# Optimization experiments

Hardware: AMD Instinct MI355X
Metric: run time of the kernel (lower is better)

## Reference

```python
"""Hybrid chunk-causal streaming-encoder layer with parallel head groups.

Each layer: pre-RMSNorm -> ONE combined input projection whose columns are
partitioned between two head groups -> group A: sparse attention over keys
chosen by a lightweight token indexer (DSA style) ; group B: multi-head latent
attention with low-rank compressed KV and a decoupled rotary key (DeepSeek-V3
style) -> each group output multiplied by its own SiLU gate path (Mamba-style
widening) -> concatenation over head groups -> ONE output projection ->
residual add.

Inputs : x (BATCH, SEQ, D_MODEL) float32 plus per-layer stacked parameters.
Output : (BATCH, SEQ, D_MODEL) float32.
All mixing is chunk-causal with CHUNK = 64: query t may read key s iff
s < (t // CHUNK + 1) * CHUNK.
"""
import jax, jax.numpy as jnp
from jax import lax
import numpy as np

D_MODEL = 1024
BATCH = 16
SEQ = 2048
DEPTH = 1

CHUNK = 64
ROPE_THETA = 10000.0
RMS_EPS = 1e-6
NEG_INF = -1e30

A_HEADS = 8
A_HEAD_DIM = 64
A_WIDTH = A_HEADS * A_HEAD_DIM
IDX_HEADS = 8
IDX_DIM = 64
IDX_ROPE_DIM = 32
TOPK_MAX = 256
SPARSE_Q_BLOCK = 32

B_HEADS = 8
B_NOPE_DIM = 64
B_ROPE_DIM = 32
B_QK_DIM = B_NOPE_DIM + B_ROPE_DIM
B_V_DIM = 64
B_WIDTH = B_HEADS * B_V_DIM
Q_LORA = 384
KV_LORA = 256
DENSE_Q_BLOCK = 128

D_MIX = A_WIDTH + B_WIDTH
IN_SPLITS = (A_WIDTH, A_WIDTH, A_WIDTH, A_WIDTH, IDX_HEADS * IDX_DIM, IDX_DIM, IDX_HEADS,
             Q_LORA, KV_LORA, B_ROPE_DIM, B_WIDTH)
D_IN = 4 * A_WIDTH + IDX_HEADS * IDX_DIM + IDX_DIM + IDX_HEADS + Q_LORA + KV_LORA + B_ROPE_DIM + B_WIDTH


def rms_norm(x, g):
    xf = x.astype(jnp.float32)
    y = xf * lax.rsqrt(jnp.mean(xf * xf, axis=-1, keepdims=True) + RMS_EPS)
    return (y * g.astype(jnp.float32)).astype(x.dtype)


def rope(x, pos):
    d = x.shape[-1]
    half = d // 2
    freqs = jnp.power(ROPE_THETA, -jnp.arange(half, dtype=jnp.float32) * 2.0 / d)
    ang = pos.astype(jnp.float32)[:, None] * freqs[None, :]
    cos = jnp.cos(ang)[None, :, None, :]
    sin = jnp.sin(ang)[None, :, None, :]
    xf = x.astype(jnp.float32)
    x1, x2 = xf[..., :half], xf[..., half:]
    return jnp.concatenate([x1 * cos - x2 * sin, x2 * cos + x1 * sin], axis=-1).astype(x.dtype)


def chunk_limit(pos):
    return (pos // CHUNK + 1) * CHUNK


def indexer_sparse_attention(q, k, v, q_idx, k_idx, w_idx, pos):
    """q,k,v (B,S,H,dh); q_idx (B,S,Hi,Di); k_idx (B,S,Di); w_idx (B,S,Hi).
    Indexer I[t,s] = sum_h w[t,h] relu(q_idx[t,h].k_idx[s]); each query keeps the
    top-k admissible keys and attends over the gathered keys/values."""
    B, S, H, dh = q.shape
    topk = min(TOPK_MAX, S // 4)
    nblk = S // SPARSE_Q_BLOCK
    key_pos = jnp.arange(S, dtype=jnp.int32)
    idx_scale = (IDX_DIM * IDX_HEADS) ** -0.5
    att_scale = dh ** -0.5

    def to_blocks(a):
        return jnp.moveaxis(a.reshape(B, nblk, SPARSE_Q_BLOCK, *a.shape[2:]), 1, 0)

    def block(args):
        qb, qib, wb, pb = args
        limit = chunk_limit(pb)
        rel = jax.nn.relu(jnp.einsum('bqhd,bsd->bqhs', qib, k_idx).astype(jnp.float32))
        score = jnp.einsum('bqhs,bqh->bqs', rel, wb.astype(jnp.float32)) * idx_scale
        admissible = key_pos[None, :] < limit[:, None]
        score = jnp.where(admissible[None], score, NEG_INF)
        _, sel = lax.top_k(score, topk)
        valid = sel < limit[None, :, None]
        k_sel = jax.vmap(lambda kb, ib: kb[ib])(k, sel)
        v_sel = jax.vmap(lambda vb, ib: vb[ib])(v, sel)
        logits = jnp.einsum('bqhd,bqkhd->bhqk', qb, k_sel).astype(jnp.float32) * att_scale
        logits = jnp.where(valid[:, None], logits, NEG_INF)
        p = jax.nn.softmax(logits, axis=-1).astype(v.dtype)
        return jnp.einsum('bhqk,bqkhd->bqhd', p, v_sel)

    out = lax.map(block, (to_blocks(q), to_blocks(q_idx), to_blocks(w_idx),
                          pos.reshape(nblk, SPARSE_Q_BLOCK)))
    return jnp.moveaxis(out, 0, 1).reshape(B, S, H, dh)


def chunk_causal_attention(q, k, v, pos):
    """q,k (B,S,H,dq); v (B,S,H,dv); block-causal chunk mask, 128-query blocks."""
    B, S, H, dq = q.shape
    dv = v.shape[-1]
    nblk = S // DENSE_Q_BLOCK
    scale = dq ** -0.5

    def block(args):
        qb, pb = args
        logits = jnp.einsum('bqhd,bshd->bhqs', qb, k).astype(jnp.float32) * scale
        mask = pos[None, :] < chunk_limit(pb)[:, None]
        logits = jnp.where(mask[None, None], logits, NEG_INF)
        p = jax.nn.softmax(logits, axis=-1).astype(v.dtype)
        return jnp.einsum('bhqs,bshd->bqhd', p, v)

    qbl = jnp.moveaxis(q.reshape(B, nblk, DENSE_Q_BLOCK, H, dq), 1, 0)
    out = lax.map(block, (qbl, pos.reshape(nblk, DENSE_Q_BLOCK)))
    return jnp.moveaxis(out, 0, 1).reshape(B, S, H, dv)


def setup_inputs(seed: int = 0) -> dict:
    key = jax.random.key(seed)
    ks = jax.random.split(key, 12)
    f32 = jnp.float32

    def gain(k, n):
        return 1.0 + 0.02 * jax.random.normal(k, (DEPTH, n), f32)

    x = jax.random.normal(ks[0], (BATCH, SEQ, D_MODEL), f32)
    norm_gain = gain(ks[1], D_MODEL)
    w_in = jax.random.normal(ks[2], (DEPTH, D_MODEL, D_IN), f32) * D_MODEL ** -0.5
    a_q_norm = gain(ks[3], A_HEAD_DIM)
    a_k_norm = gain(ks[4], A_HEAD_DIM)
    b_q_latent_norm = gain(ks[5], Q_LORA)
    b_kv_latent_norm = gain(ks[6], KV_LORA)
    w_uq = jax.random.normal(ks[7], (DEPTH, Q_LORA, B_HEADS * B_QK_DIM), f32) * Q_LORA ** -0.5
    w_ukv = jax.random.normal(ks[8], (DEPTH, KV_LORA, B_HEADS * (B_NOPE_DIM + B_V_DIM)), f32) * KV_LORA ** -0.5
    b_q_norm = gain(ks[9], B_QK_DIM)
    b_k_norm = gain(ks[10], B_QK_DIM)
    w_out = jax.random.normal(ks[11], (DEPTH, D_MIX, D_MODEL), f32) * D_MIX ** -0.5
    return {"x": x, "norm_gain": norm_gain, "w_in": w_in, "a_q_norm": a_q_norm,
            "a_k_norm": a_k_norm, "b_q_latent_norm": b_q_latent_norm,
            "b_kv_latent_norm": b_kv_latent_norm, "w_uq": w_uq, "w_ukv": w_ukv,
            "b_q_norm": b_q_norm, "b_k_norm": b_k_norm, "w_out": w_out}


def reference(x, norm_gain, w_in, a_q_norm, a_k_norm, b_q_latent_norm, b_kv_latent_norm,
              w_uq, w_ukv, b_q_norm, b_k_norm, w_out):
    B, S, _ = x.shape
    pos = jnp.arange(S, dtype=jnp.int32)
    offsets = [int(o) for o in np.cumsum(IN_SPLITS)[:-1]]
    h = x
    for l in range(DEPTH):
        xn = rms_norm(h, norm_gain[l])
        proj = xn @ w_in[l]
        (q_a, k_a, v_a, g_a, q_i, k_i, w_i,
         c_q, c_kv, k_rope, g_b) = jnp.split(proj, offsets, axis=-1)

        q_a = rope(rms_norm(q_a.reshape(B, S, A_HEADS, A_HEAD_DIM), a_q_norm[l]), pos)
        k_a = rope(rms_norm(k_a.reshape(B, S, A_HEADS, A_HEAD_DIM), a_k_norm[l]), pos)
        v_a = v_a.reshape(B, S, A_HEADS, A_HEAD_DIM)
        q_i = q_i.reshape(B, S, IDX_HEADS, IDX_DIM)
        q_i = jnp.concatenate([rope(q_i[..., :IDX_ROPE_DIM], pos), q_i[..., IDX_ROPE_DIM:]], axis=-1)
        k_i = k_i[:, :, None, :]
        k_i = jnp.concatenate([rope(k_i[..., :IDX_ROPE_DIM], pos), k_i[..., IDX_ROPE_DIM:]], axis=-1)[:, :, 0, :]
        o_a = indexer_sparse_attention(q_a, k_a, v_a, q_i, k_i, w_i, pos)

        q_b = (rms_norm(c_q, b_q_latent_norm[l]) @ w_uq[l]).reshape(B, S, B_HEADS, B_QK_DIM)
        kv = (rms_norm(c_kv, b_kv_latent_norm[l]) @ w_ukv[l]).reshape(B, S, B_HEADS, B_NOPE_DIM + B_V_DIM)
        k_nope, v_b = kv[..., :B_NOPE_DIM], kv[..., B_NOPE_DIM:]
        k_rope_h = jnp.broadcast_to(k_rope[:, :, None, :], (B, S, B_HEADS, B_ROPE_DIM))
        k_b = jnp.concatenate([k_nope, k_rope_h], axis=-1)
        q_b = rms_norm(q_b, b_q_norm[l])
        k_b = rms_norm(k_b, b_k_norm[l])
        q_b = jnp.concatenate([q_b[..., :B_NOPE_DIM], rope(q_b[..., B_NOPE_DIM:], pos)], axis=-1)
        k_b = jnp.concatenate([k_b[..., :B_NOPE_DIM], rope(k_b[..., B_NOPE_DIM:], pos)], axis=-1)
        o_b = chunk_causal_attention(q_b, k_b, v_b, pos)

        mixed = jnp.concatenate([o_a.reshape(B, S, A_WIDTH) * jax.nn.silu(g_a),
                                 o_b.reshape(B, S, B_WIDTH) * jax.nn.silu(g_b)], axis=-1)
        h = h + mixed @ w_out[l]
    return h
```

## Files before the change

kernel.hip:

```cpp
#include <hip/hip_runtime.h>
#include <cstdint>
#include <cstdio>

constexpr int BATCH = 16, SEQ = 2048, DMODEL = 1024, MTOK = BATCH * SEQ;
constexpr int NP = 3840;
constexpr int C_QA = 0, C_KA = 512, C_VA = 1024, C_GA = 1536, C_QI = 2048, C_GB = 2560, C_CQ = 3072, C_CKV = 3456, C_KI = 3712, C_KR = 3776, C_WI = 3808;
constexpr int D_IN_OLD = 3816;
constexpr float RMS_EPS = 1e-6f;
constexpr float LOG2E = 1.4426950408889634f;
constexpr float C2A = 0.125f * LOG2E;
constexpr float C2B = 0.10206207261596575f * LOG2E;

constexpr size_t MiB = 1u << 20;
constexpr size_t WS_CTL = 0;
constexpr size_t WS_WIN = 2 * MiB;
constexpr size_t WS_WUQ = 10 * MiB;
constexpr size_t WS_WUKV = 11 * MiB;
constexpr size_t WS_WOUT = 12 * MiB;
constexpr size_t WS_ROPE = 14 * MiB;
constexpr size_t WS_GAINS = 15 * MiB;
constexpr size_t WS_XN = 16 * MiB;
constexpr size_t WS_MIXED = WS_XN;
constexpr size_t WS_PROJ = 80 * MiB;
constexpr size_t WS_QB = 320 * MiB;
// ... 265 lines not shown
}
__device__ __forceinline__ int wukv_phys2src(int n) {
    const int t = n >> 8, p = n & 255, bj = p >> 7, wcc = (p >> 5) & 3, i = p & 31;
    return 128 * (2 * t + (wcc >> 1)) + 64 * (wcc & 1) + 32 * bj + i;
}
__device__ __forceinline__ void wtrans_tile(LAS float* t, const float* __restrict__ W, int K, int Nold, bf16* __restrict__ WT, int n0, int k0, int mode, const float* __restrict__ gain, int tid) {
    __syncthreads();
    for (int i = tid; i < 4096; i += 512) { const int kk = i >> 6, nn = i & 63; const int n = n0 + nn; const int src = (mode == 1) ? win_phys2src(n) : (mode == 2) ? wukv_phys2src(n) : n;
        float v = (src >= 0) ? W[(size_t)(k0 + kk) * Nold + src] : 0.f; if (gain) v *= gain[k0 + kk];
        t[kk * 65 + nn] = v; }
    __syncthreads();
    for (int i = tid; i < 4096; i += 512) { const int nn = i >> 6, kk = i & 63; WT[(size_t)(n0 + nn) * K + k0 + kk] = (bf16)f2bf(t[kk * 65 + nn]); }
}

__device__ __forceinline__ float wave_sum(float v) {
#pragma unroll
    for (int o = 1; o < 64; o <<= 1) v += __shfl_xor(v, o);
    return v;
}
__device__ __forceinline__ void rmsnorm_x_row(const float* __restrict__ x, const float* __restrict__ g, bf16* __restrict__ xn, int row, int lane) {
    const f32x4_t* xr = (const f32x4_t*)(x + (size_t)row * DMODEL) + lane;
    const f32x4_t* gr = (const f32x4_t*)g + lane;
    f32x4_t v[4]; float s = 0.f;
#pragma unroll
    for (int j = 0; j < 4; ++j) { v[j] = xr[64 * j]; s += (v[j].x * v[j].x + v[j].y * v[j].y) + (v[j].z * v[j].z + v[j].w * v[j].w); }
    const float rs = 1.0f / sqrtf(wave_sum(s) * (1.0f / DMODEL) + RMS_EPS);
    u32x2_t* o = (u32x2_t*)(xn + (size_t)row * DMODEL) + lane;
#pragma unroll
    for (int j = 0; j < 4; ++j) { const f32x4_t gg = gr[64 * j]; u32x2_t w; w.x = pk2(v[j].x * rs * gg.x, v[j].y * rs * gg.y); w.y = pk2(v[j].z * rs * gg.z, v[j].w * rs * gg.w); o[64 * j] = w; }
}


namespace pg8 {
__device__ __forceinline__ float silu_f(float g) { return g / (1.0f + __expf(-g)); }
__device__ __forceinline__ float dot4(const f32x4 a) { return (a[0] * a[0] + a[1] * a[1]) + (a[2] * a[2] + a[3] * a[3]); }
__device__ __forceinline__ u32x4 pack8(const f32x4 a, const f32x4 b) { u32x4 w; w.x = cvt_pk_bf16(a[0], a[1]); w.y = cvt_pk_bf16(a[2], a[3]); w.z = cvt_pk_bf16(b[0], b[1]); w.w = cvt_pk_bf16(b[2], b[3]); return w; }
typedef unsigned u32x2 __attribute__((ext_vector_type(2)));
__device__ __forceinline__ u32x2 pack4(const f32x4 a) { u32x2 w; w.x = cvt_pk_bf16(a[0], a[1]); w.y = cvt_pk_bf16(a[2], a[3]); return w; }

struct EpiProj {
    static constexpr bool PERM = true, AFTER_DRAIN = false;
    bf16_t* P; float* ssq; const float* aq_g; const float* ak_g; const float* rc; const float* rs;
    __device__ __forceinline__ void operator()(const f32x4 (&acc)[2][2][4][2], const Unit& u, int wr, int wc, int fr, int fq) const {
        asm volatile("" : "+v"(fr), "+v"(fq));
        const int tile = u.pn; const int row0 = u.pm * BM + wr * 64 + fr;
        if (tile < 4) {
            const bool isk = tile >= 2; const float* g = isk ? ak_g : aq_g; const float sc = isk ? 1.0f : C2A;
            const int colbase = (isk ? C_KA : C_QA) + 64 * (4 * (tile & 1) + wc) + 8 * fq;
            const f32x4 g1a = *(const f32x4*)(g + 8 * fq), g1b = *(const f32x4*)(g + 8 * fq + 4), g2a = *(const f32x4*)(g + 32 + 8 * fq), g2b = *(const f32x4*)(g + 36 + 8 * fq);
#pragma unroll
            for (int ai = 0; ai < 2; ++ai)
#pragma unroll
                for (int m = 0; m < 4; ++m) {
                    const int row = row0 + ai * HALF + m * 16, pos = row & (SEQ - 1);
                    const f32x4 x1a = acc[ai][0][m][0], x1b = acc[ai][0][m][1], x2a = acc[ai][1][m][0], x2b = acc[ai][1][m][1];
                    float ss = (dot4(x1a) + dot4(x1b)) + (dot4(x2a) + dot4(x2b));
                    ss += __shfl_xor(ss, 16); ss += __shfl_xor(ss, 32);
                    const float rn = sc / sqrtf(ss * (1.0f / 64.0f) + RMS_EPS);
                    const float* cp = rc + pos * 32 + 8 * fq; const float* sp = rs + pos * 32 + 8 * fq;
                    const f32x4 ca = *(const f32x4*)cp, cb = *(const f32x4*)(cp + 4), sa = *(const f32x4*)sp, sb = *(const f32x4*)(sp + 4);
                    const f32x4 a0 = x1a * rn * g1a, a1 = x1b * rn * g1b, b0 = x2a * rn * g2a, b1 = x2b * rn * g2b;
                    bf16_t* dst = P + (size_t)row * NP + colbase;
                    *(u32x4*)dst = pack8(a0 * ca - b0 * sa, a1 * cb - b1 * sb);
                    *(u32x4*)(dst + 32) = pack8(b0 * ca + a0 * sa, b1 * cb + a1 * sb);
                }
        } else if (tile == 8 || tile == 9) {
            const int colbase = C_QI + 64 * (4 * (tile - 8) + wc);
#pragma unroll
            for (int ai = 0; ai < 2; ++ai)
#pragma unroll
                for (int m = 0; m < 4; ++m) {
                    const int row = row0 + ai * HALF + m * 16, pos = row & (SEQ - 1);
                    const float* cp = rc + pos * 32 + 8 * fq; const float* sp = rs + pos * 32 + 8 * fq;
                    const f32x4 c0 = *(const f32x4*)cp, c1 = *(const f32x4*)(cp + 4), s0 = *(const f32x4*)sp, s1 = *(const f32x4*)(sp + 4);
                    const f32x4 c = (f32x4){c0[0], c0[2], c1[0], c1[2]}, s = (f32x4){s0[0], s0[2], s1[0], s1[2]};
                    const f32x4 x1 = acc[ai][0][m][0], x2 = acc[ai][0][m][1];
                    bf16_t* dst = P + (size_t)row * NP + colbase;
                    *(u32x2*)(dst + 4 * fq) = pack4(x1 * c - x2 * s);
                    *(u32x2*)(dst + 16 + 4 * fq) = pack4(x2 * c + x1 * s);
                    *(u32x4*)(dst + 32 + 8 * fq) = pack8(acc[ai][1][m][0], acc[ai][1][m][1]);
                }
        } else if (tile == 14) {
#pragma unroll
            for (int ai = 0; ai < 2; ++ai)
#pragma unroll
                for (int m = 0; m < 4; ++m) {
                    const int row = row0 + ai * HALF + m * 16, pos = row & (SEQ - 1);
                    bf16_t* dst = P + (size_t)row * NP + tile * BM;
                    float ss = dot4(acc[ai][0][m][0]) + dot4(acc[ai][0][m][1]);
                    ss += __shfl_xor(ss, 16); ss += __shfl_xor(ss, 32);
                    if (fq == 0) ssq[(size_t)row * 24 + 16 + wc] = ss;
                    *(u32x4*)(dst + 32 * wc + 8 * fq) = pack8(acc[ai][0][m][0], acc[ai][0][m][1]);
                    if (wc == 0) {
                        const float* cp = rc + pos * 32 + 8 * fq; const float* sp = rs + pos * 32 + 8 * fq;
                        const f32x4 c0 = *(const f32x4*)cp, c1 = *(const f32x4*)(cp + 4), s0 = *(const f32x4*)sp, s1 = *(const f32x4*)(sp + 4);
                        const f32x4 c = (f32x4){c0[0], c0[2], c1[0], c1[2]}, s = (f32x4){s0[0], s0[2], s1[0], s1[2]};
                        const f32x4 x1 = acc[ai][1][m][0], x2 = acc[ai][1][m][1];
                        *(u32x2*)(dst + HALF + 4 * fq) = pack4(x1 * c - x2 * s);
                        *(u32x2*)(dst + HALF + 16 + 4 * fq) = pack4(x2 * c + x1 * s);
                    } else {
                        *(u32x4*)(dst + HALF + 32 * wc + 8 * fq) = pack8(acc[ai][1][m][0], acc[ai][1][m][1]);
                    }
                }
        } else {
            const bool gate = (tile == 6 || tile == 7 || tile == 10 || tile == 11), lat = (tile >= 12);
#pragma unroll
            for (int ai = 0; ai < 2; ++ai)
#pragma unroll
                for (int m = 0; m < 4; ++m) {
                    const int row = row0 + ai * HALF + m * 16;
                    bf16_t* dst = P + (size_t)row * NP + tile * BM + 32 * wc + 8 * fq;
#pragma unroll
                    for (int bj = 0; bj < 2; ++bj) {
                        f32x4 v0 = acc[ai][bj][m][0], v1 = acc[ai][bj][m][1];
                        if (lat) { float ss = dot4(v0) + dot4(v1); ss += __shfl_xor(ss, 16); ss += __shfl_xor(ss, 32);
                            if (fq == 0) ssq[(size_t)row * 24 + (tile == 12 ? 4 * bj : 8 + 4 * bj) + wc] = ss; }
                        if (gate) { v0 = (f32x4){silu_f(v0[0]), silu_f(v0[1]), silu_f(v0[2]), silu_f(v0[3])}; v1 = (f32x4){silu_f(v1[0]), silu_f(v1[1]), silu_f(v1[2]), silu_f(v1[3])}; }
                        *(u32x4*)(dst + bj * HALF) = pack8(v0, v1);
                    }
                }
        }
    }
};

struct EpiKV {
    static constexpr bool PERM = true, AFTER_DRAIN = false;
    bf16_t* KB; bf16_t* VB; const bf16_t* P; const float* ssq; const float* bk_g; const float* rc; const float* rs;
    __device__ __forceinline__ float row_rkv(int row) const {
        const f32x4 q0 = *(const f32x4*)(ssq + (size_t)row * 24 + 12), q1 = *(const f32x4*)(ssq + (size_t)row * 24 + 16);
        return 1.0f / sqrtf((((q0[0] + q0[1]) + (q0[2] + q0[3])) + ((q1[0] + q1[1]) + (q1[2] + q1[3]))) * (1.0f / 256.0f) + RMS_EPS);
    }
    __device__ __forceinline__ void operator()(const f32x4 (&acc)[2][2][4][2], const Unit& u, int wr, int wc, int fr, int fq) const {
        asm volatile("" : "+v"(fr), "+v"(fq));
        const int head = 2 * u.pn + (wc >> 1); const int row0 = u.pm * BM + wr * 64 + fr;
        if (wc & 1) {
#pragma unroll
            for (int ai = 0; ai < 2; ++ai)
#pragma unroll
                for (int m = 0; m < 4; ++m) {
                    const int row = row0 + ai * HALF + m * 16;
                    const float rkv = row_rkv(row);
                    bf16_t* dst = VB + (size_t)row * 512 + 64 * head + 8 * fq;
#pragma unroll
                    for (int bj = 0; bj < 2; ++bj) *(u32x4*)(dst + 32 * bj) = pack8(acc[ai][bj][m][0] * rkv, acc[ai][bj][m][1] * rkv);
                    asm volatile("" ::: "memory");
                }
        } else {
#pragma unroll
            for (int ai = 0; ai < 2; ++ai)
#pragma unroll
                for (int m = 0; m < 4; ++m) {
                    const int row = row0 + ai * HALF + m * 16, pos = row & (SEQ - 1);
                    const float rkv = row_rkv(row);
                    const u32x2 k1 = *(const u32x2*)(P + (size_t)row * NP + C_KR + 4 * fq), k2 = *(const u32x2*)(P + (size_t)row * NP + C_KR + 16 + 4 * fq);
                    const f32x4 x1 = (f32x4){bflo(k1.x), bfhi(k1.x), bflo(k1.y), bfhi(k1.y)}, x2 = (f32x4){bflo(k2.x), bfhi(k2.x), bflo(k2.y), bfhi(k2.y)};
                    float ssn = (dot4(acc[ai][0][m][0]) + dot4(acc[ai][0][m][1])) + (dot4(acc[ai][1][m][0]) + dot4(acc[ai][1][m][1]));
                    float ssr = dot4(x1) + dot4(x2);
                    ssn += __shfl_xor(ssn, 16); ssn += __shfl_xor(ssn, 32); ssr += __shfl_xor(ssr, 16); ssr += __shfl_xor(ssr, 32);
                    const float rk = 1.0f / sqrtf((ssn * rkv * rkv + ssr) * (1.0f / 96.0f) + RMS_EPS);
                    bf16_t* dst = KB + (size_t)row * 768 + 96 * head;
                    const float sn = rkv * rk;
#pragma unroll
                    for (int bj = 0; bj < 2; ++bj) { const f32x4 g0 = *(const f32x4*)(bk_g + 32 * bj + 8 * fq), g1 = *(const f32x4*)(bk_g + 32 * bj + 8 * fq + 4);
                        *(u32x4*)(dst + 32 * bj + 8 * fq) = pack8(acc[ai][bj][m][0] * sn * g0, acc[ai][bj][m][1] * sn * g1); }
                    const f32x4 gr1 = *(const f32x4*)(bk_g + 64 + 4 * fq), gr2 = *(const f32x4*)(bk_g + 80 + 4 * fq);
                    const float* cp = rc + pos * 32 + 8 * fq; const float* sp = rs + pos * 32 + 8 * fq;
                    const f32x4 c0 = *(const f32x4*)cp, c1 = *(const f32x4*)(cp + 4), s0 = *(const f32x4*)sp, s1 = *(const f32x4*)(sp + 4);
                    const f32x4 c = (f32x4){c0[0], c0[2], c1[0], c1[2]}, s = (f32x4){s0[0], s0[2], s1[0], s1[2]};
                    const f32x4 a = x1 * rk * gr1, b = x2 * rk * gr2;
                    *(u32x2*)(dst + 64 + 4 * fq) = pack4(a * c - b * s);
                    *(u32x2*)(dst + 80 + 4 * fq) = pack4(b * c + a * s);
                    asm volatile("" ::: "memory");
                }
        }
    }
};
}

constexpr int IDX_QPITCH = 1040;
constexpr int IDX_LDS = 32 * IDX_QPITCH + 2 * 8 * 32 * 4 + 8 * 32 * 4;
constexpr int TOPK = 256;

__device__ __forceinline__ unsigned sortable_key(float x) { const unsigned u = __builtin_bit_cast(unsigned, x + 0.0f); return (u & 0x80000000u) ? ~u : (u | 0x80000000u); }

__device__ __forceinline__ void indexer_unit(LAS unsigned char* lds, const bf16* __restrict__ proj, unsigned long long* __restrict__ mask, int b, int qb) {
    const int tid = opaque_tid(), lane = tid & 63, w = __builtin_amdgcn_readfirstlane(tid >> 6), r32 = lane & 31, hi = lane >> 5;
    const int L = 64 * ((qb >> 1) + 1), nt32 = L >> 5;
    const int nloc = (nt32 - w + 7) >> 3;
    unsigned long long* mbase = mask + ((size_t)(b * 64 + qb) * 64) * 16;
    if (L <= TOPK) {
        for (int i = 0; i < nloc; ++i) { const int j = w + 8 * i; if (lane < 16) mbase[(size_t)j * 16 + lane] = ~0ull; }
        return;
    }
    const size_t row0 = (size_t)b * SEQ + 32 * qb;
    __syncthreads();
    for (int c = tid; c < 32 * 64; c += 512) { const int r = c >> 6, ch = c & 63;
        *(LAS u32x4_t*)(lds + r * IDX_QPITCH + ch * 16) = *(const u32x4_t*)(proj + (row0 + r) * NP + C_QI + ch * 8); }
    LAS float* wl = (LAS float*)(lds + 32 * IDX_QPITCH + 2048);
    if (tid < 256) { const int q = tid & 31, hh = tid >> 5; wl[hh * 32 + q] = bf2f(proj[(row0 + q) * NP + C_WI + hh]); }
    __syncthreads();
    unsigned key[8][16];
    const LAS unsigned char* qrow = lds + r32 * IDX_QPITCH + hi * 16;
#pragma unroll
    for (int i = 0; i < 8; ++i) {
        if (i < nloc) {
            const int j = w + 8 * i;
            const bf16* kp = proj + ((size_t)b * SEQ + 32 * j + r32) * NP + C_KI + 8 * hi;
            bf16x8_t kf[4];
#pragma unroll
            for (int s = 0; s < 4; ++s) kf[s] = *(const bf16x8_t*)(kp + 16 * s);
            f32x16_t tot;
#pragma unroll
            for (int r = 0; r < 16; ++r) tot[r] = 0.f;
#pragma unroll 1
            for (int h = 0; h < 8; ++h) {
                const float wh = wl[h * 32 + r32];
                f32x16_t acc;
#pragma unroll
                for (int r = 0; r < 16; ++r) acc[r] = 0.f;
#pragma unroll
                for (int s = 0; s < 4; ++s) { const bf16x8_t qf = *(const LAS bf16x8_t*)(qrow + (64 * h + 16 * s) * 2); acc = __builtin_amdgcn_mfma_f32_32x32x16_bf16(kf[s], qf, acc, 0, 0, 0); }
#pragma unroll
                for (int r = 0; r < 16; ++r) tot[r] = fmaf(wh, fmaxf(acc[r], 0.f), tot[r]);
            }
#pragma unroll
            for (int r = 0; r < 16; ++r) key[i][r] = sortable_key(tot[r]);
            __builtin_amdgcn_sched_barrier(0);
        } else {
#pragma unroll
            for (int r = 0; r < 16; ++r) key[i][r] = 0u;
        }
    }
    LAS int* cnts = (LAS int*)(lds + 32 * IDX_QPITCH);
    int step = 0;
#define IDX_REDUCE(cntvar, totvar) do { int c_ = (cntvar); c_ += __shfl_xor(c_, 32); const int buf_ = (step & 1) * 256; ++step; \
        if (lane < 32) cnts[buf_ + w * 32 + lane] = c_; __syncthreads(); int t_ = 0; _Pragma("unroll") for (int ww = 0; ww < 8; ++ww) t_ += cnts[buf_ + ww * 32 + r32]; (totvar) = t_; } while (0)
    unsigned T = 0u;
    for (int bit = 31; bit >= 0; --bit) {
        const unsigned cand = T | (1u << bit);
        int cnt = 0;
#pragma unroll
        for (int i = 0; i < 8; ++i) if (i < nloc) {
#pragma unroll
            for (int r = 0; r < 16; ++r) cnt += (key[i][r] >= cand) ? 1 : 0; }
        int tot; IDX_REDUCE(cnt, tot);
        if (tot >= TOPK) T = cand;
    }
    int cgt = 0, ceq = 0;
#pragma unroll
    for (int i = 0; i < 8; ++i) if (i < nloc) {
#pragma unroll
        for (int r = 0; r < 16; ++r) { cgt += (key[i][r] > T) ? 1 : 0; ceq += (key[i][r] == T) ? 1 : 0; } }
    int tgt, teq; IDX_REDUCE(cgt, tgt); IDX_REDUCE(ceq, teq);
    const int need = TOPK - tgt;
    int X = 1 << 20;
    if (__any(teq > need)) {
        X = 0;
        for (int bit = 10; bit >= 0; --bit) {
            const int cand = X | (1 << bit);
            int cnt = 0;
#pragma unroll
            for (int i = 0; i < 8; ++i) if (i < nloc) {
                const int ti = cand - 32 * (w + 8 * i) - 4 * hi;
#pragma unroll
                for (int r = 0; r < 16; ++r) cnt += (key[i][r] == T && ((r & 3) + 8 * (r >> 2)) < ti) ? 1 : 0; }
            int tot; IDX_REDUCE(cnt, tot);
            if (tot < need) X = cand;
        }
    }
#undef IDX_REDUCE
#pragma unroll
    for (int i = 0; i < 8; ++i) if (i < nloc) {
        const int j = w + 8 * i;
        const int xi = X - 32 * j - 4 * hi;
        unsigned long long mine = 0ull;
#pragma unroll
        for (int r = 0; r < 16; ++r) {
            const bool sel = (key[i][r] > T) || (key[i][r] == T && ((r & 3) + 8 * (r >> 2)) <= xi);
            const unsigned long long bal = __ballot(sel);
            if (lane == r) mine = bal; }
        if (lane < 16) mbase[(size_t)j * 16 + lane] = mine;
    }
}

struct AttnArgs { const bf16* Q; const bf16* K; const bf16* V; const bf16* G; bf16* O; const unsigned long long* mask; const float* ssq; const float* qg; const float* rc; const float* rs;
                  int qpitch, qhs, kpitch, khs, vpitch, vhs, gpitch, ocol; };
namespace fa {
using bf16x8=__attribute__((ext_vector_type(8)))short;
using s16x4=__attribute__((ext_vector_type(4)))short;
using f32x16=__attribute__((ext_vector_type(16)))float;
using u32x4=__attribute__((ext_vector_type(4)))unsigned;
constexpr int SEQ=2048,D=64;
constexpr int NW=8,QBLK=32,QB=QBLK*NW,KVBLK=64,NQB=SEQ/QB;
__device__ __forceinline__ int crow(int r,int hi){return (r&3)+8*(r>>2)+4*hi;}
#define SBAR() __builtin_amdgcn_sched_barrier(0)
__device__ __forceinline__ void allneg(f32x16&p0,f32x16&p1){
  const float NEG=-INFINITY;
  #pragma unroll
  for(int r=0;r<16;++r){p0[r]=NEG;p1[r]=NEG;}
}

constexpr int NSLOT=3, SLOTB=8192, SLOTKMAX=12288;
constexpr int LDS_K=0, LDS_V=NSLOT*SLOTKMAX, LDS_WS=LDS_V+NSLOT*SLOTB, LDS_OST=LDS_WS+NW*64*4, LDS_BYTES=LDS_OST+NW*4096;
__device__ __forceinline__ void glds16(const void*gsrc,unsigned lds_dst){unsigned keep;
  asm volatile("s_mov_b32 %0, m0\n\ts_mov_b32 m0, %2\n\ts_nop 0\n\tglobal_load_lds_dwordx4 %1, off\n\ts_mov_b32 m0, %0":"=&s"(keep):"v"(gsrc),"s"(lds_dst):"memory");}
__device__ __forceinline__ float max3f(float a,float b,float c){float r;asm("v_max3_f32 %0, %1, %2, %3":"=v"(r):"v"(a),"v"(b),"v"(c));return r;}
__device__ __forceinline__ float max2f(float a,float b){float r;asm("v_max_f32_e32 %0, %1, %2":"=v"(r):"v"(a),"v"(b));return r;}
__device__ __forceinline__ float fadd_s(float a,float b){float r;asm("v_add_f32_e32 %0, %1, %2":"=v"(r):"v"(a),"v"(b));return r;}
__device__ __forceinline__ float fsub_s(float a,float b){float r;asm("v_sub_f32_e32 %0, %1, %2":"=v"(r):"v"(a),"v"(b));return r;}
typedef float f32x2_t __attribute__((ext_vector_type(2))); typedef __bf16 bf16x2_t __attribute__((ext_vector_type(2)));
__device__ __forceinline__ unsigned cvtpk_s(float lo,float hi){f32x2_t v={lo,hi};bf16x2_t b=__builtin_convertvector(v,bf16x2_t);return __builtin_bit_cast(unsigned,b);}
#define WAIT_BAR(N) asm volatile("s_waitcnt vmcnt(" #N ") lgkmcnt(0)\n\ts_barrier":::"memory")

template<int NS> __device__ __forceinline__ void qkt(f32x16&p0,f32x16&p1,const char*Kslot,const bf16x8*qr,int r32,int hi){
// ... 51 lines not shown
  const cmask_t mrow=SEL?(cmask_t)(a.mask+((size_t)(b*64+(q0>>5)+wid)*64)*16):(cmask_t)nullptr;
  unsigned long long mk[32];
  const unsigned lds0=(unsigned)(uintptr_t)shm;
  float*wsf=(float*)(shm+LDS_WS)+wid*64;
  const bf16*ksrc=Kh+(long)lane*kpitch+wid*8;
  const bf16*vsrc=Vh+(long)(16*(wid&3)+(lane>>2))*vpitch+(wid>>2)*32+(lane&3)*8;
  const unsigned kdst=lds0+LDS_K+wid*1024, vdst=lds0+LDS_V+wid*1024;
  const bf16*ksrc2=Kh+(long)lane*kpitch+(8+(wid&3))*8; const unsigned kdst2=lds0+LDS_K+(8+(wid&3))*1024;
  #define KS(sl) (((sl)>>2)*NS)
  #define DMA_K(t,slot) do{ glds16(ksrc+(long)(t)*KVBLK*kpitch,(unsigned)__builtin_amdgcn_readfirstlane(kdst+KS(slot))); if constexpr(NS==6) glds16(ksrc2+(long)(t)*KVBLK*kpitch,(unsigned)__builtin_amdgcn_readfirstlane(kdst2+KS(slot))); }while(0)
  #define WB2() do{ if constexpr(NS==6){WAIT_BAR(3);}else{WAIT_BAR(2);} }while(0)
  #define DMA_V(t,slot) glds16(vsrc+(long)(t)*KVBLK*vpitch,(unsigned)__builtin_amdgcn_readfirstlane(vdst+(slot)))
  const int vb0=(int)(lds0+LDS_V)+((lane>>4)&1)*32+(lane&3)*8+(4*hi+((lane&15)>>2))*64;
  const char*Kbase=shm+LDS_K; bf16x8 kf[2*NS];
  const lds_cptr shm3=(lds_cptr)shm; const lds_cptr kp0=shm3+LDS_K+hi*1024+r32*16; const lds_cptr vp0=shm3+LDS_V+((lane>>4)&1)*32+(lane&3)*8+(4*hi+((lane&15)>>2))*64;
  const int NT=(q0+QB)/KVBLK;
  DMA_K(0,0);DMA_V(0,0);DMA_K(1,SLOTB);
  bf16x8 qr[NS];
  #pragma unroll
  for(int d0=0;d0<NS;++d0)qr[d0]=*reinterpret_cast<const bf16x8*>(&Qw[(long)r32*qpitch+d0*16+hi*8]);
  if constexpr(QN){
    static_assert(NS==6,"QN is the 96-dim head group");
    const long row=rowbase+q0+wid*QBLK+r32; const int pos=q0+wid*QBLK+r32;
    float qv[6][8]; float ss=0.f;
    #pragma unroll
    for(int d0=0;d0<6;++d0){
      #pragma unroll
      for(int j=0;j<8;++j){ qv[d0][j]=bf2f((unsigned short)qr[d0][j]); ss+=qv[d0][j]*qv[d0][j]; } }
    ss+=__shfl_xor(ss,32);
    const float*sq=a.ssq+row*24; float msq=0.f;
    #pragma unroll
    for(int i=0;i<12;++i)msq+=sq[i];
    msq=msq*(1.0f/384.0f)+1e-6f;
    const float rn=C2B/sqrtf(ss*(1.0f/96.0f)+1e-6f*msq);
    const float*gq=a.qg+8*hi;
    #pragma unroll
    for(int d0=0;d0<4;++d0){
      #pragma unroll
      for(int j=0;j<8;++j)qv[d0][j]*=rn*gq[16*d0+j]; }
    const float*cp=a.rc+pos*32+16*hi,*sp=a.rs+pos*32+16*hi;
    #pragma unroll
    for(int j=0;j<8;++j){ const float x1=qv[4][j]*rn*gq[64+j],x2=qv[5][j]*rn*gq[80+j],c=cp[2*j],s=sp[2*j]; qv[4][j]=x1*c-x2*s; qv[5][j]=x2*c+x1*s; }
    #pragma unroll
    for(int d0=0;d0<6;++d0){ u32x4 w;
      #pragma unroll
      for(int e=0;e<4;++e)w[e]=pk2(qv[d0][2*e],qv[d0][2*e+1]);
      qr[d0]=__builtin_bit_cast(bf16x8,w); }
  }
  float l_reg=0.f;f32x16 o[2];o[0]=f32x16{};o[1]=f32x16{};
  const int qrel=wid*QBLK+r32;
  #define CMASK(P0,P1,t) do{int jb_=(t)-(NT-4); if(jb_>(wid>>1))allneg(P0,P1);}while(0)
  #define MKLOAD(t) do{ if constexpr(SEL){ const cmask_t mw_=mrow+(long)(t)*32; _Pragma("unroll") for(int r=0;r<32;++r)mk[r]=mw_[r]; } }while(0)
  #define MKZ(X,B,WB) do{ if constexpr(SEL){ _Pragma("unroll") for(int r=0;r<4;++r)X[(B)+r]=__builtin_amdgcn_inverse_ballot_w64(mk[(WB)+(B)+r])?X[(B)+r]:0.f; } }while(0)
  #define START(P0,P1) do{ _Pragma("unroll") for(int r=0;r<16;++r)P0[r]=__builtin_amdgcn_exp2f(P0[r]); }while(0)
  #define RESC() do{}while(0)
  f32x16 pA0,pA1,pB0,pB1;
  int sl_prev=0,sl_cur=0,sl_next=SLOTB;
  #define ROT() do{sl_prev=sl_cur;sl_cur=sl_next;sl_next=(sl_next==(NSLOT-1)*SLOTB)?0:sl_next+SLOTB;}while(0)
  MKLOAD(0);
  DMA_K(2,2*SLOTB);
  if constexpr(NS==6){WAIT_BAR(5);}else{WAIT_BAR(3);}
  qkt<NS>(pA0,pA1,Kbase,qr,r32,hi);asm volatile("s_nop 15\n\ts_nop 7":"+v"(pA0),"+v"(pA1));CMASK(pA0,pA1,0);
  START(pA0,pA1);
  _Pragma("unroll") for(int r=0;r<16;++r)pA1[r]=__builtin_amdgcn_exp2f(pA1[r]);
  MKZ(pA0,0,0);MKZ(pA0,4,0);MKZ(pA0,8,0);MKZ(pA0,12,0);MKZ(pA1,0,16);MKZ(pA1,4,16);MKZ(pA1,8,16);MKZ(pA1,12,16);
  WAIT_BAR(0);
  DMA_K(3,0);DMA_V(1,SLOTB);
// ... 143 lines not shown
    nloc = mine > 0u ? mine : 1u; nx = cnt > 0u ? cnt : 1u;
}

__device__ __forceinline__ void xcd_barrier(const XcdBarrier& b) {
    asm volatile("s_waitcnt vmcnt(0)" ::: "memory");
    __syncthreads();
    if (threadIdx.x == 0) {
        unsigned* bar = b.bar;
        __builtin_amdgcn_s_waitcnt(0);
        unsigned nloc = b.st[0], nx = b.st[1];
        if (nloc == 0u) { xcd_barrier_complete(bar, b.x, nloc, nx); b.st[0] = nloc; b.st[1] = nx; }
        const unsigned old = xb_add(&bar[XB_XSUB(b.x)], 1u);
        const unsigned gen = old / nloc;
        if (old + 1u == (gen + 1u) * nloc) {
            __builtin_amdgcn_fence(__ATOMIC_RELEASE, "agent");
            asm volatile("s_waitcnt vmcnt(0)" ::: "memory");
            const unsigned og = xb_add(&bar[XB_TOP], 1u);
            const unsigned tg = og / nx;
            if (og + 1u == (tg + 1u) * nx) xb_add(&bar[XB_TOPGEN], 1u);
            else XB_SPIN(xb_ld(&bar[XB_TOPGEN]) == tg, bar);
            __builtin_amdgcn_fence(__ATOMIC_ACQUIRE, "agent");
            xb_add(&bar[XB_XGEN(b.x)], 1u);
            asm volatile("s_waitcnt vmcnt(0)" ::: "memory");
        } else {
            XB_SPIN(xb_ld(&bar[XB_XGEN(b.x)]) == gen, bar);
            __builtin_amdgcn_fence(__ATOMIC_ACQUIRE, "agent");
            asm volatile("s_waitcnt vmcnt(0)" ::: "memory");
        }
    }
    __syncthreads();
}

constexpr int NWAVES = 8;
constexpr int RING_BYTES = 131072;
constexpr int LDSCTL_OFF = RING_BYTES, MISC_OFF = LDSCTL_OFF + 320;
constexpr int LDS_BYTES = 147456;
constexpr int CW_BAR = 4096;
constexpr size_t CTL_ZERO_BYTES = 64 * 1024;
static_assert((CW_BAR + XCD_BAR_WORDS) * 4 <= (int)CTL_ZERO_BYTES, "barrier words inside the memset region");

struct MegaArgs { const float* in[12]; float* out; unsigned char* ws; };

__global__ void __launch_bounds__(NWAVES * 64, 2) mega_fwd(MegaArgs args) {
    extern __shared__ __attribute__((aligned(16))) unsigned char lds_raw[];
    LAS unsigned char* lds = (LAS unsigned char*)lds_raw;
    const int tid = opaque_tid(), lane = tid & 63; const int wave = __builtin_amdgcn_readfirstlane(tid >> 6);
    const int G = gridDim.x, bx = blockIdx.x, vcu = (G % 8 == 0) ? (bx % 8) * (G / 8) + bx / 8 : bx;
    unsigned char* const ws = args.ws;
#define WSP(T, off) ((T*)(ws + (off)))
    float* const GAINS = WSP(float, WS_GAINS);

    for (int u = tid; u < (LDS_BYTES - LDSCTL_OFF) / 4; u += NWAVES * 64) ((LAS unsigned*)(lds + LDSCTL_OFF))[u] = 0u;
    __syncthreads();
    XcdBarrier bar = xcd_barrier_post((unsigned*)(ws + WS_CTL) + CW_BAR, (volatile LAS unsigned*)(lds + MISC_OFF) + 8);

    const int gw = vcu * NWAVES + wave, NGW = G * NWAVES;

    {
        float* RC = WSP(float, WS_ROPE); float* RS = RC + SEQ * 32;
        for (int i = vcu * 512 + tid; i < SEQ * 32; i += G * 512) rope_table_elem(RC, RS, i);
        if (vcu == 0 && tid < 320) { const int i = tid; GAINS[i] = (i < 64) ? args.in[3][i] : (i < 128) ? args.in[4][i - 64] : (i < 224) ? args.in[9][i - 128] : args.in[10][i - 224]; }
        constexpr int T_IN = (NP / 64) * 16, T_UQ = 12 * 6, T_UKV = 16 * 4, T_OUT = 16 * 16;
        LAS float* tile = (LAS float*)lds;
        for (int it = vcu; it < T_IN + T_UQ + T_UKV + T_OUT; it += G) {
            int r = it;
            if (r < T_IN) { wtrans_tile(tile, args.in[2], 1024, D_IN_OLD, WSP(bf16, WS_WIN), (r % (NP / 64)) * 64, (r / (NP / 64)) * 64, 1, nullptr, tid); continue; } r -= T_IN;
            if (r < T_UQ) { wtrans_tile(tile, args.in[7], 384, 768, WSP(bf16, WS_WUQ), (r % 12) * 64, (r / 12) * 64, 0, args.in[5], tid); continue; } r -= T_UQ;
            if (r < T_UKV) { wtrans_tile(tile, args.in[8], 256, 1024, WSP(bf16, WS_WUKV), (r % 16) * 64, (r / 16) * 64, 2, args.in[6], tid); continue; } r -= T_UKV;
            wtrans_tile(tile, args.in[11], 1024, 1024, WSP(bf16, WS_WOUT), (r % 16) * 64, (r / 16) * 64, 0, nullptr, tid);
// ... 70 lines not shown
```

Baseline: 1.041 ms.

## Replace indexer bitwise top-k search with per-query LDS radix-select histograms

The indexer's top-k selection used to be a 32-step bitwise threshold search. Each step needed a block-wide count reduction through LDS and `__syncthreads`. It now stores each query's scores in LDS and runs a 4-pass, 8-bit radix select per wave using LDS atomic histograms and DPP scans, then builds the selection masks with ballots. The score MFMA shape changes to 16x16x32. Separately, the epilogues switch to hardware rsq/rcp/exp2 intrinsics and permlane-swap reductions. The extra LDS scratch raises the block's LDS use to about 155 KiB, which can reduce how many blocks fit per CU compared with the declared two.

```diff
diff --git a/kernel.hip b/kernel.hip
--- a/kernel.hip
+++ b/kernel.hip
@@ -321,7 +321,13 @@
 
 
 namespace pg8 {
-__device__ __forceinline__ float silu_f(float g) { return g / (1.0f + __expf(-g)); }
+__device__ __forceinline__ float silu_f(float g) { return g * __builtin_amdgcn_rcpf(1.0f + __builtin_amdgcn_exp2f(g * -1.4426950408889634f)); }
+__device__ __forceinline__ float fq_sum(float v) {
+    const auto a = __builtin_amdgcn_permlane16_swap(__float_as_uint(v), __float_as_uint(v), false, false);
+    v = __uint_as_float(a[0]) + __uint_as_float(a[1]);
+    const auto b = __builtin_amdgcn_permlane32_swap(__float_as_uint(v), __float_as_uint(v), false, false);
+    return __uint_as_float(b[0]) + __uint_as_float(b[1]);
+}
 __device__ __forceinline__ float dot4(const f32x4 a) { return (a[0] * a[0] + a[1] * a[1]) + (a[2] * a[2] + a[3] * a[3]); }
 __device__ __forceinline__ u32x4 pack8(const f32x4 a, const f32x4 b) { u32x4 w; w.x = cvt_pk_bf16(a[0], a[1]); w.y = cvt_pk_bf16(a[2], a[3]); w.z = cvt_pk_bf16(b[0], b[1]); w.w = cvt_pk_bf16(b[2], b[3]); return w; }
 typedef unsigned u32x2 __attribute__((ext_vector_type(2)));
@@ -344,8 +350,8 @@
                     const int row = row0 + ai * HALF + m * 16, pos = row & (SEQ - 1);
                     const f32x4 x1a = acc[ai][0][m][0], x1b = acc[ai][0][m][1], x2a = acc[ai][1][m][0], x2b = acc[ai][1][m][1];
                     float ss = (dot4(x1a) + dot4(x1b)) + (dot4(x2a) + dot4(x2b));
-                    ss += __shfl_xor(ss, 16); ss += __shfl_xor(ss, 32);
-                    const float rn = sc / sqrtf(ss * (1.0f / 64.0f) + RMS_EPS);
+                    ss = fq_sum(ss);
+                    const float rn = sc * __builtin_amdgcn_rsqf(ss * (1.0f / 64.0f) + RMS_EPS);
                     const float* cp = rc + pos * 32 + 8 * fq; const float* sp = rs + pos * 32 + 8 * fq;
                     const f32x4 ca = *(const f32x4*)cp, cb = *(const f32x4*)(cp + 4), sa = *(const f32x4*)sp, sb = *(const f32x4*)(sp + 4);
                     const f32x4 a0 = x1a * rn * g1a, a1 = x1b * rn * g1b, b0 = x2a * rn * g2a, b1 = x2b * rn * g2b;
@@ -377,7 +383,7 @@
                     const int row = row0 + ai * HALF + m * 16, pos = row & (SEQ - 1);
                     bf16_t* dst = P + (size_t)row * NP + tile * BM;
                     float ss = dot4(acc[ai][0][m][0]) + dot4(acc[ai][0][m][1]);
-                    ss += __shfl_xor(ss, 16); ss += __shfl_xor(ss, 32);
+                    ss = fq_sum(ss);
                     if (fq == 0) ssq[(size_t)row * 24 + 16 + wc] = ss;
                     *(u32x4*)(dst + 32 * wc + 8 * fq) = pack8(acc[ai][0][m][0], acc[ai][0][m][1]);
                     if (wc == 0) {
@@ -402,7 +408,7 @@
 #pragma unroll
                     for (int bj = 0; bj < 2; ++bj) {
                         f32x4 v0 = acc[ai][bj][m][0], v1 = acc[ai][bj][m][1];
-                        if (lat) { float ss = dot4(v0) + dot4(v1); ss += __shfl_xor(ss, 16); ss += __shfl_xor(ss, 32);
+                        if (lat) { float ss = dot4(v0) + dot4(v1); ss = fq_sum(ss);
                             if (fq == 0) ssq[(size_t)row * 24 + (tile == 12 ? 4 * bj : 8 + 4 * bj) + wc] = ss; }
                         if (gate) { v0 = (f32x4){silu_f(v0[0]), silu_f(v0[1]), silu_f(v0[2]), silu_f(v0[3])}; v1 = (f32x4){silu_f(v1[0]), silu_f(v1[1]), silu_f(v1[2]), silu_f(v1[3])}; }
                         *(u32x4*)(dst + bj * HALF) = pack8(v0, v1);
@@ -417,7 +423,7 @@
     bf16_t* KB; bf16_t* VB; const bf16_t* P; const float* ssq; const float* bk_g; const float* rc; const float* rs;
     __device__ __forceinline__ float row_rkv(int row) const {
         const f32x4 q0 = *(const f32x4*)(ssq + (size_t)row * 24 + 12), q1 = *(const f32x4*)(ssq + (size_t)row * 24 + 16);
-        return 1.0f / sqrtf((((q0[0] + q0[1]) + (q0[2] + q0[3])) + ((q1[0] + q1[1]) + (q1[2] + q1[3]))) * (1.0f / 256.0f) + RMS_EPS);
+        return __builtin_amdgcn_rsqf((((q0[0] + q0[1]) + (q0[2] + q0[3])) + ((q1[0] + q1[1]) + (q1[2] + q1[3]))) * (1.0f / 256.0f) + RMS_EPS);
     }
     __device__ __forceinline__ void operator()(const f32x4 (&acc)[2][2][4][2], const Unit& u, int wr, int wc, int fr, int fq) const {
         asm volatile("" : "+v"(fr), "+v"(fq));
@@ -445,8 +451,8 @@
                     const f32x4 x1 = (f32x4){bflo(k1.x), bfhi(k1.x), bflo(k1.y), bfhi(k1.y)}, x2 = (f32x4){bflo(k2.x), bfhi(k2.x), bflo(k2.y), bfhi(k2.y)};
                     float ssn = (dot4(acc[ai][0][m][0]) + dot4(acc[ai][0][m][1])) + (dot4(acc[ai][1][m][0]) + dot4(acc[ai][1][m][1]));
                     float ssr = dot4(x1) + dot4(x2);
-                    ssn += __shfl_xor(ssn, 16); ssn += __shfl_xor(ssn, 32); ssr += __shfl_xor(ssr, 16); ssr += __shfl_xor(ssr, 32);
-                    const float rk = 1.0f / sqrtf((ssn * rkv * rkv + ssr) * (1.0f / 96.0f) + RMS_EPS);
+                    ssn = fq_sum(ssn); ssr = fq_sum(ssr);
+                    const float rk = __builtin_amdgcn_rsqf((ssn * rkv * rkv + ssr) * (1.0f / 96.0f) + RMS_EPS);
                     bf16_t* dst = KB + (size_t)row * 768 + 96 * head;
                     const float sn = rkv * rk;
 #pragma unroll
@@ -466,109 +472,150 @@
 };
 }
 
+constexpr int IDX_KPITCH = 2048 * 4 + 16;
 constexpr int IDX_QPITCH = 1040;
-constexpr int IDX_LDS = 32 * IDX_QPITCH + 2 * 8 * 32 * 4 + 8 * 32 * 4;
+constexpr int IDX_KEYS = 0, IDX_QT = 16 * IDX_KPITCH, IDX_W = IDX_QT + 16 * IDX_QPITCH, IDX_M = IDX_W + 16 * 8 * 4, IDX_MP = 65, IDX_END = IDX_M + 32 * IDX_MP * 4;
 constexpr int TOPK = 256;
-
+typedef float f32x4i_t __attribute__((ext_vector_type(4)));
+
+__device__ __forceinline__ unsigned wave_sum_u32(unsigned v) {
+    v += (unsigned)__builtin_amdgcn_update_dpp(0, (int)v, 0xB1, 0xF, 0xF, false);
+    v += (unsigned)__builtin_amdgcn_update_dpp(0, (int)v, 0x4E, 0xF, 0xF, false);
+    v += (unsigned)__builtin_amdgcn_update_dpp(0, (int)v, 0x141, 0xF, 0xF, false);
+    v += (unsigned)__builtin_amdgcn_update_dpp(0, (int)v, 0x140, 0xF, 0xF, false);
+    const auto a = __builtin_amdgcn_permlane16_swap(v, v, false, false); v = a[0] + a[1];
+    const auto b = __builtin_amdgcn_permlane32_swap(v, v, false, false); return b[0] + b[1];
+}
+__device__ __forceinline__ unsigned wave_incl_scan_u32(unsigned v) {
+    v += (unsigned)__builtin_amdgcn_update_dpp(0, (int)v, 0x111, 0xF, 0xF, false);
+    v += (unsigned)__builtin_amdgcn_update_dpp(0, (int)v, 0x112, 0xF, 0xF, false);
+    v += (unsigned)__builtin_amdgcn_update_dpp(0, (int)v, 0x114, 0xF, 0xF, false);
+    v += (unsigned)__builtin_amdgcn_update_dpp(0, (int)v, 0x118, 0xF, 0xF, false);
+    v += (unsigned)__builtin_amdgcn_update_dpp(0, (int)v, 0x142, 0xA, 0xF, false);
+    v += (unsigned)__builtin_amdgcn_update_dpp(0, (int)v, 0x143, 0xC, 0xF, false);
+    return v;
+}
 __device__ __forceinline__ unsigned sortable_key(float x) { const unsigned u = __builtin_bit_cast(unsigned, x + 0.0f); return (u & 0x80000000u) ? ~u : (u | 0x80000000u); }
 
 __device__ __forceinline__ void indexer_unit(LAS unsigned char* lds, const bf16* __restrict__ proj, unsigned long long* __restrict__ mask, int b, int qb) {
-    const int tid = opaque_tid(), lane = tid & 63, w = __builtin_amdgcn_readfirstlane(tid >> 6), r32 = lane & 31, hi = lane >> 5;
+    const int tid = opaque_tid(), lane = tid & 63, w = __builtin_amdgcn_readfirstlane(tid >> 6);
     const int L = 64 * ((qb >> 1) + 1), nt32 = L >> 5;
-    const int nloc = (nt32 - w + 7) >> 3;
     unsigned long long* mbase = mask + ((size_t)(b * 64 + qb) * 64) * 16;
     if (L <= TOPK) {
-        for (int i = 0; i < nloc; ++i) { const int j = w + 8 * i; if (lane < 16) mbase[(size_t)j * 16 + lane] = ~0ull; }
+        for (int j = w; j < nt32; j += 8) if (lane < 16) mbase[(size_t)j * 16 + lane] = ~0ull;
         return;
     }
-    const size_t row0 = (size_t)b * SEQ + 32 * qb;
+    const int ni = L >> 6, nt16 = L >> 4;
+    LAS unsigned* Mw = (LAS unsigned*)(lds + IDX_M);
+    for (int sub = 0; sub < 2; ++sub) {
+        const size_t row0 = (size_t)b * SEQ + 32 * qb + 16 * sub;
+        __syncthreads();
+        for (int c = tid; c < 16 * 64; c += 512) { const int r = c >> 6, ch = c & 63;
+            *(LAS u32x4_t*)(lds + IDX_QT + r * IDX_QPITCH + ch * 16) = *(const u32x4_t*)(proj + (row0 + r) * NP + C_QI + ch * 8); }
+        if (tid < 128) { const int q = tid & 15, hh = tid >> 4; ((LAS float*)(lds + IDX_W))[hh * 16 + q] = bf2f(proj[(row0 + q) * NP + C_WI + hh]); }
+        __syncthreads();
+        {
+            const int q = lane & 15, g = lane >> 4;
+            const LAS unsigned char* qrow = lds + IDX_QT + q * IDX_QPITCH + g * 16;
+            const LAS float* wl = (const LAS float*)(lds + IDX_W) + q;
+            bf16x8_t qf[8][2]; float wv[8];
+#pragma unroll
+            for (int h = 0; h < 8; ++h) { qf[h][0] = *(const LAS bf16x8_t*)(qrow + (64 * h) * 2); qf[h][1] = *(const LAS bf16x8_t*)(qrow + (64 * h + 32) * 2); wv[h] = wl[h * 16]; }
+            const bf16* kp = proj + ((size_t)b * SEQ + q) * NP + C_KI + 8 * g;
+            bf16x8_t kn0 = *(const bf16x8_t*)(kp + (size_t)(16 * w) * NP), kn1 = *(const bf16x8_t*)(kp + (size_t)(16 * w) * NP + 32);
+            for (int j = w; j < nt16; j += 8) {
+                const bf16x8_t kf0 = kn0, kf1 = kn1;
+                if (j + 8 < nt16) { kn0 = *(const bf16x8_t*)(kp + (size_t)(16 * (j + 8)) * NP); kn1 = *(const bf16x8_t*)(kp + (size_t)(16 * (j + 8)) * NP + 32); }
+                f32x4i_t tot = (f32x4i_t){0.f, 0.f, 0.f, 0.f};
+#pragma unroll
+                for (int h = 0; h < 8; ++h) {
+                    f32x4i_t acc = (f32x4i_t){0.f, 0.f, 0.f, 0.f};
+                    acc = __builtin_amdgcn_mfma_f32_16x16x32_bf16(kf0, qf[h][0], acc, 0, 0, 0);
+                    acc = __builtin_amdgcn_mfma_f32_16x16x32_bf16(kf1, qf[h][1], acc, 0, 0, 0);
+#pragma unroll
+                    for (int r = 0; r < 4; ++r) tot[r] = fmaf(wv[h], fmaxf(acc[r], 0.f), tot[r]);
+                }
+                u32x4_t kk; kk.x = sortable_key(tot[0]); kk.y = sortable_key(tot[1]); kk.z = sortable_key(tot[2]); kk.w = sortable_key(tot[3]);
+                *(LAS u32x4_t*)(lds + IDX_KEYS + q * IDX_KPITCH + (16 * j + 4 * g) * 4) = kk;
+            }
+            const int Lr = (L + 255) & ~255;
+            for (int c = tid; c < 16 * ((Lr - L) >> 2); c += 512) { const int r = c / ((Lr - L) >> 2), ch = c % ((Lr - L) >> 2);
+                *(LAS u32x4_t*)(lds + IDX_KEYS + r * IDX_KPITCH + (L + 4 * ch) * 4) = (u32x4_t){0u, 0u, 0u, 0u}; }
+        }
+        __syncthreads();
+#pragma unroll 1
+        for (int qi = 0; qi < 2; ++qi) {
+            const int q = 2 * w + qi;
+            const LAS unsigned* krow = (const LAS unsigned*)(lds + IDX_KEYS + q * IDX_KPITCH) + lane;
+            unsigned key[32];
+#pragma unroll
+            for (int i4 = 0; i4 < 8; ++i4) {
+                if (4 * i4 < ni) {
+#pragma unroll
+                    for (int i = 4 * i4; i < 4 * i4 + 4; ++i) key[i] = krow[64 * i];
+                } else {
+#pragma unroll
+                    for (int i = 4 * i4; i < 4 * i4 + 4; ++i) key[i] = 0u;
+                } }
+            LAS unsigned* hist = (LAS unsigned*)(lds + IDX_QT) + w * 336;
+            unsigned T = 0u; int need = TOPK, ceq = 0; const unsigned dummy = 256u + (unsigned)lane;
+#pragma unroll
+            for (int pass = 0; pass < 4; ++pass) {
+                const int shift = 24 - 8 * pass;
+                ((LAS u32x4_t*)hist)[lane] = (u32x4_t){0u, 0u, 0u, 0u};
+                asm volatile("s_waitcnt lgkmcnt(0)" ::: "memory");
+#pragma unroll
+                for (int i4 = 0; i4 < 8; ++i4) if (4 * i4 < ni) {
+#pragma unroll
+                    for (int i = 4 * i4; i < 4 * i4 + 4; ++i) {
+                        const unsigned k = key[i];
+                        const bool mt = (pass == 0) ? true : ((k >> ((shift + 8) & 31)) == (T >> ((shift + 8) & 31)));
+                        __hip_atomic_fetch_add(hist + (mt ? ((k >> shift) & 255u) : dummy), 1u, __ATOMIC_RELAXED, __HIP_MEMORY_SCOPE_WORKGROUP);
+                    } }
+                asm volatile("s_waitcnt lgkmcnt(0)" ::: "memory");
+                const int base = 4 * (63 - lane);
+                const u32x4_t h4 = *(const LAS u32x4_t*)(hist + base);
+                const unsigned s = (h4.x + h4.y) + (h4.z + h4.w);
+                const unsigned pin = wave_incl_scan_u32(s);
+                const unsigned long long bm = __ballot(pin >= (unsigned)need);
+                const int ls = __builtin_amdgcn_readfirstlane(__builtin_ctzll(bm | 0x8000000000000000ull));
+                unsigned c = pin - s; int dig; unsigned kn, ce;
+                if (c + h4.w >= (unsigned)need) { dig = base + 3; kn = (unsigned)need - c; ce = h4.w; }
+                else { c += h4.w;
+                    if (c + h4.z >= (unsigned)need) { dig = base + 2; kn = (unsigned)need - c; ce = h4.z; }
+                    else { c += h4.z;
+                        if (c + h4.y >= (unsigned)need) { dig = base + 1; kn = (unsigned)need - c; ce = h4.y; }
+                        else { c += h4.y; dig = base; kn = (unsigned)need - c; ce = h4.x; } } }
+                const unsigned digit = (unsigned)__builtin_amdgcn_readlane(dig, ls);
+                need = __builtin_amdgcn_readlane((int)kn, ls); ceq = __builtin_amdgcn_readlane((int)ce, ls);
+                T |= digit << shift;
+            }
+            const int cge = (ceq == need) ? TOPK : TOPK + 1;
+            int taken = 0; unsigned mlo = 0u, mhi = 0u;
+#define IDX_SELSTEP(I) { unsigned long long sel; \
+                if (cge == TOPK) sel = __ballot(key[I] >= T && key[I] != 0u); \
+                else { const bool eq = key[I] == T; const unsigned long long em = __ballot(eq); \
+                       const int rank = taken + (int)__builtin_amdgcn_mbcnt_hi((unsigned)(em >> 32), __builtin_amdgcn_mbcnt_lo((unsigned)em, 0u)); \
+                       sel = __ballot(key[I] > T || (eq && rank < need)); taken += __popcll(em); } \
+                const unsigned slo = (unsigned)sel, shi = (unsigned)(sel >> 32); \
+                asm volatile("v_writelane_b32 %0, %1, %2" : "+v"(mlo) : "s"(slo), "n"(I)); asm volatile("v_writelane_b32 %0, %1, %2" : "+v"(mhi) : "s"(shi), "n"(I)); }
+#define IDX_SELGRP(G) if (4 * (G) < ni) { IDX_SELSTEP(4 * (G)) IDX_SELSTEP(4 * (G) + 1) IDX_SELSTEP(4 * (G) + 2) IDX_SELSTEP(4 * (G) + 3) }
+            IDX_SELGRP(0) IDX_SELGRP(1) IDX_SELGRP(2) IDX_SELGRP(3) IDX_SELGRP(4) IDX_SELGRP(5) IDX_SELGRP(6) IDX_SELGRP(7)
+#undef IDX_SELGRP
+#undef IDX_SELSTEP
+            if (lane < 32) { LAS unsigned* mrow = Mw + (16 * sub + q) * IDX_MP; mrow[2 * lane] = mlo; mrow[2 * lane + 1] = mhi; }
+        }
+    }
     __syncthreads();
-    for (int c = tid; c < 32 * 64; c += 512) { const int r = c >> 6, ch = c & 63;
-        *(LAS u32x4_t*)(lds + r * IDX_QPITCH + ch * 16) = *(const u32x4_t*)(proj + (row0 + r) * NP + C_QI + ch * 8); }
-    LAS float* wl = (LAS float*)(lds + 32 * IDX_QPITCH + 2048);
-    if (tid < 256) { const int q = tid & 31, hh = tid >> 5; wl[hh * 32 + q] = bf2f(proj[(row0 + q) * NP + C_WI + hh]); }
-    __syncthreads();
-    unsigned key[8][16];
-    const LAS unsigned char* qrow = lds + r32 * IDX_QPITCH + hi * 16;
-#pragma unroll
-    for (int i = 0; i < 8; ++i) {
-        if (i < nloc) {
-            const int j = w + 8 * i;
-            const bf16* kp = proj + ((size_t)b * SEQ + 32 * j + r32) * NP + C_KI + 8 * hi;
-            bf16x8_t kf[4];
-#pragma unroll
-            for (int s = 0; s < 4; ++s) kf[s] = *(const bf16x8_t*)(kp + 16 * s);
-            f32x16_t tot;
-#pragma unroll
-            for (int r = 0; r < 16; ++r) tot[r] = 0.f;
-#pragma unroll 1
-            for (int h = 0; h < 8; ++h) {
-                const float wh = wl[h * 32 + r32];
-                f32x16_t acc;
-#pragma unroll
-                for (int r = 0; r < 16; ++r) acc[r] = 0.f;
-#pragma unroll
-                for (int s = 0; s < 4; ++s) { const bf16x8_t qf = *(const LAS bf16x8_t*)(qrow + (64 * h + 16 * s) * 2); acc = __builtin_amdgcn_mfma_f32_32x32x16_bf16(kf[s], qf, acc, 0, 0, 0); }
-#pragma unroll
-                for (int r = 0; r < 16; ++r) tot[r] = fmaf(wh, fmaxf(acc[r], 0.f), tot[r]);
-            }
-#pragma unroll
-            for (int r = 0; r < 16; ++r) key[i][r] = sortable_key(tot[r]);
-            __builtin_amdgcn_sched_barrier(0);
-        } else {
-#pragma unroll
-            for (int r = 0; r < 16; ++r) key[i][r] = 0u;
+    {
+        const int q = lane & 31, hi = lane >> 5;
+        for (int j = w; j < nt32; j += 8) {
+            const unsigned h2 = Mw[q * IDX_MP + j] >> (4 * hi);
+            unsigned long long mine = 0ull;
+#pragma unroll
+            for (int r = 0; r < 16; ++r) { const unsigned long long bal = __ballot(((h2 >> ((r & 3) + 8 * (r >> 2))) & 1u) != 0u); if (lane == r) mine = bal; }
+            if (lane < 16) mbase[(size_t)j * 16 + lane] = mine;
         }
-    }
-    LAS int* cnts = (LAS int*)(lds + 32 * IDX_QPITCH);
-    int step = 0;
-#define IDX_REDUCE(cntvar, totvar) do { int c_ = (cntvar); c_ += __shfl_xor(c_, 32); const int buf_ = (step & 1) * 256; ++step; \
-        if (lane < 32) cnts[buf_ + w * 32 + lane] = c_; __syncthreads(); int t_ = 0; _Pragma("unroll") for (int ww = 0; ww < 8; ++ww) t_ += cnts[buf_ + ww * 32 + r32]; (totvar) = t_; } while (0)
-    unsigned T = 0u;
-    for (int bit = 31; bit >= 0; --bit) {
-        const unsigned cand = T | (1u << bit);
-        int cnt = 0;
-#pragma unroll
-        for (int i = 0; i < 8; ++i) if (i < nloc) {
-#pragma unroll
-            for (int r = 0; r < 16; ++r) cnt += (key[i][r] >= cand) ? 1 : 0; }
-        int tot; IDX_REDUCE(cnt, tot);
-        if (tot >= TOPK) T = cand;
-    }
-    int cgt = 0, ceq = 0;
-#pragma unroll
-    for (int i = 0; i < 8; ++i) if (i < nloc) {
-#pragma unroll
-        for (int r = 0; r < 16; ++r) { cgt += (key[i][r] > T) ? 1 : 0; ceq += (key[i][r] == T) ? 1 : 0; } }
-    int tgt, teq; IDX_REDUCE(cgt, tgt); IDX_REDUCE(ceq, teq);
-    const int need = TOPK - tgt;
-    int X = 1 << 20;
-    if (__any(teq > need)) {
-        X = 0;
-        for (int bit = 10; bit >= 0; --bit) {
-            const int cand = X | (1 << bit);
-            int cnt = 0;
-#pragma unroll
-            for (int i = 0; i < 8; ++i) if (i < nloc) {
-                const int ti = cand - 32 * (w + 8 * i) - 4 * hi;
-#pragma unroll
-                for (int r = 0; r < 16; ++r) cnt += (key[i][r] == T && ((r & 3) + 8 * (r >> 2)) < ti) ? 1 : 0; }
-            int tot; IDX_REDUCE(cnt, tot);
-            if (tot < need) X = cand;
-        }
-    }
-#undef IDX_REDUCE
-#pragma unroll
-    for (int i = 0; i < 8; ++i) if (i < nloc) {
-        const int j = w + 8 * i;
-        const int xi = X - 32 * j - 4 * hi;
-        unsigned long long mine = 0ull;
-#pragma unroll
-        for (int r = 0; r < 16; ++r) {
-            const bool sel = (key[i][r] > T) || (key[i][r] == T && ((r & 3) + 8 * (r >> 2)) <= xi);
-            const unsigned long long bal = __ballot(sel);
-            if (lane == r) mine = bal; }
-        if (lane < 16) mbase[(size_t)j * 16 + lane] = mine;
     }
 }
 
@@ -686,7 +733,7 @@
     #pragma unroll
     for(int i=0;i<12;++i)msq+=sq[i];
     msq=msq*(1.0f/384.0f)+1e-6f;
-    const float rn=C2B/sqrtf(ss*(1.0f/96.0f)+1e-6f*msq);
+    const float rn=C2B*__builtin_amdgcn_rsqf(ss*(1.0f/96.0f)+1e-6f*msq);
     const float*gq=a.qg+8*hi;
     #pragma unroll
     for(int d0=0;d0<4;++d0){
@@ -896,9 +943,10 @@
 }
 
 constexpr int NWAVES = 8;
-constexpr int RING_BYTES = 131072;
+constexpr int RING_BYTES = 157696;
 constexpr int LDSCTL_OFF = RING_BYTES, MISC_OFF = LDSCTL_OFF + 320;
-constexpr int LDS_BYTES = 147456;
+constexpr int LDS_BYTES = 158720;
+static_assert(IDX_END <= RING_BYTES && fa::ATTN_LDS_BYTES <= RING_BYTES && pg8::STAGE_BYTES <= RING_BYTES, "phase scratch fits");
 constexpr int CW_BAR = 4096;
 constexpr size_t CTL_ZERO_BYTES = 64 * 1024;
 static_assert((CW_BAR + XCD_BAR_WORDS) * 4 <= (int)CTL_ZERO_BYTES, "barrier words inside the memset region");
```

New measurement: 971.0 us. 1.07x faster.
